# Optimization experiments

Hardware: AMD Instinct MI355X
Metric: run time of the kernel (lower is better)

## Reference

```python
import jax, jax.numpy as jnp
from jax import lax

D_MODEL = 2048
BATCH = 2
SEQ = 4096
DEPTH = 1
DEC_BATCH = 8
DEC_SEQ = 4
PAST_LEN = 16384

HEAD_DIM = 128
MIX_WIDTH = D_MODEL
CONV_CH = D_MODEL // 4
ATTN_WIDTH = MIX_WIDTH - CONV_CH
N_ATTN_HEADS = ATTN_WIDTH // HEAD_DIM
DILATION_GROUPS = ((128, 1), (512, 4), (2048, 16))
HEADS_PER_GROUP = N_ATTN_HEADS // len(DILATION_GROUPS)
CONV_K = 31
FFN_HIDDEN = ((8 * D_MODEL + 2) // 3 + 255) // 256 * 256
ROPE_THETA = 10000.0
DEEPNORM_ALPHA = (2.0 * DEPTH) ** 0.25
DEEPNORM_BETA = (8.0 * DEPTH) ** -0.25
LN_EPS = 1e-5
Q_BLOCK = 128
ATTN_SCALE = HEAD_DIM ** -0.5
W_IN_COLS = 3 * ATTN_WIDTH + 2 * CONV_CH
SPLITS = (ATTN_WIDTH, 2 * ATTN_WIDTH, 3 * ATTN_WIDTH, 3 * ATTN_WIDTH + CONV_CH)


def _layer_norm(x, g, b):
    xf = x.astype(jnp.float32)
    mu = jnp.mean(xf, axis=-1, keepdims=True)
    var = jnp.mean(jnp.square(xf - mu), axis=-1, keepdims=True)
    return ((xf - mu) * lax.rsqrt(var + LN_EPS) * g.astype(jnp.float32) + b.astype(jnp.float32)).astype(x.dtype)


def _rope(x, pos):
    half = HEAD_DIM // 2
    inv = ROPE_THETA ** (-jnp.arange(half, dtype=jnp.float32) / half)
    ang = pos.astype(jnp.float32)[:, None] * inv[None, :]
    cos = jnp.cos(ang)[:, None, :]
    sin = jnp.sin(ang)[:, None, :]
    x1 = x[..., :half].astype(jnp.float32)
    x2 = x[..., half:].astype(jnp.float32)
    return jnp.concatenate([x1 * cos - x2 * sin, x2 * cos + x1 * sin], axis=-1).astype(x.dtype)


def _attend(s, v, spec):
    m = jnp.max(s, axis=-1, keepdims=True)
    e = jnp.exp(s - m)
    den = jnp.sum(e, axis=-1, keepdims=True)
    out = jnp.einsum(spec, (e / den).astype(v.dtype), v)
    lse = (m + jnp.log(den))[..., 0]
    return out, lse


def _dilated_prompt(q, k, v, window, dilation):
    B, S, H, Dh = q.shape
    L = S // dilation
    nk = window // dilation
    n_blk = -(-L // Q_BLOCK)
    Lp = n_blk * Q_BLOCK

    def to_classes(t):
        return t.reshape(B, L, dilation, H, Dh).transpose(0, 2, 1, 3, 4)

    qb = jnp.pad(to_classes(q), ((0, 0), (0, 0), (0, Lp - L), (0, 0), (0, 0)))
    qb = qb.reshape(B, dilation, n_blk, Q_BLOCK, H, Dh)
    kpad = ((0, 0), (0, 0), (nk, Lp - L), (0, 0), (0, 0))
    kc = jnp.pad(to_classes(k), kpad)
    vc = jnp.pad(to_classes(v), kpad)
    blk = jnp.arange(n_blk)[:, None]
    idx = blk * Q_BLOCK + jnp.arange(Q_BLOCK + nk)[None, :]
    kb = kc[:, :, idx]
    vb = vc[:, :, idx]
    s = jnp.einsum('brnqhe,brnkhe->brnhqk', qb, kb).astype(jnp.float32) * ATTN_SCALE
    qq = jnp.arange(Q_BLOCK)[:, None]
    kk = jnp.arange(Q_BLOCK + nk)[None, :]
    dist = qq - kk + nk
    kidx = blk[:, :, None] * Q_BLOCK + kk[None] - nk
    valid = (dist >= 0)[None] & (dist <= nk)[None] & (kidx >= 0)
    s = jnp.where(valid[None, None, :, None], s, -jnp.inf)
    out, lse = _attend(s, vb, 'brnhqk,brnkhe->brnqhe')
    out = out.reshape(B, dilation, Lp, H, Dh)[:, :, :L].transpose(0, 2, 1, 3, 4).reshape(B, S, H, Dh)
    lse = lse.transpose(0, 1, 2, 4, 3).reshape(B, dilation, Lp, H)[:, :, :L]
    lse = lse.transpose(0, 2, 1, 3).reshape(B, S, H)
    return out, lse


def _dilated_sample(q, k_hist, v_hist, window, dilation):
    B, T, H, Dh = q.shape
    buf = k_hist.shape[1] - T
    nk = window // dilation
    idx = buf + jnp.arange(T)[:, None] - dilation * jnp.arange(nk + 1)[None, :]
    valid = idx >= 0
    idx = jnp.maximum(idx, 0)
    kg = k_hist[:, idx]
    vg = v_hist[:, idx]
    s = jnp.einsum('bthe,btjhe->bhtj', q, kg).astype(jnp.float32) * ATTN_SCALE
    s = jnp.where(valid[None, None], s, -jnp.inf)
    out, lse = _attend(s, vg, 'bhtj,btjhe->bthe')
    return out, lse.transpose(0, 2, 1)


def _layer(x, pos, kv_bufs, conv_buf, w_in, w_out, conv_w, conv_b, conv_ln_g, conv_ln_b,
           ln1_g, ln1_b, w_gate, w_up, w_down, ln2_g, ln2_b):
    B, T, _ = x.shape
    h = jnp.einsum('btd,de->bte', x, w_in)
    q, k, v, a, g = jnp.split(h, SPLITS, axis=-1)
    q = _rope(q.reshape(B, T, N_ATTN_HEADS, HEAD_DIM), pos)
    k = _rope(k.reshape(B, T, N_ATTN_HEADS, HEAD_DIM), pos)
    v = v.reshape(B, T, N_ATTN_HEADS, HEAD_DIM)

    outs, lses, new_kv = [], [], []
    for gi, (window, dilation) in enumerate(DILATION_GROUPS):
        hs = slice(gi * HEADS_PER_GROUP, (gi + 1) * HEADS_PER_GROUP)
        qg, kg, vg = q[:, :, hs], k[:, :, hs], v[:, :, hs]
        kv_new = jnp.stack([kg, vg], axis=2)
        if kv_bufs is None:
            o, l = _dilated_prompt(qg, kg, vg, window, dilation)
            keep = min(window, T)
            new_kv.append(kv_new[:, T - keep:])
        else:
            kv_hist = jnp.concatenate([kv_bufs[gi], kv_new], axis=1)
            o, l = _dilated_sample(qg, kv_hist[:, :, 0], kv_hist[:, :, 1], window, dilation)
            new_kv.append(kv_hist[:, T:])
        outs.append(o)
        lses.append(l)
    alpha = jax.nn.softmax(jnp.stack(lses, axis=0), axis=0)
    attn = jnp.concatenate([o * alpha[i][..., None].astype(o.dtype) for i, o in enumerate(outs)], axis=2)
    attn = attn.reshape(B, T, ATTN_WIDTH)

    u = a * jax.nn.sigmoid(g)
    if conv_buf is None:
        conv_buf = jnp.zeros((B, CONV_K - 1, CONV_CH), u.dtype)
    u_hist = jnp.concatenate([conv_buf, u], axis=1)
    c = lax.conv_general_dilated(u_hist, conv_w[:, None, :].astype(u.dtype), (1,), 'VALID',
                                 dimension_numbers=('NWC', 'WIO', 'NWC'),
                                 feature_group_count=CONV_CH) + conv_b
    c = jax.nn.silu(_layer_norm(c, conv_ln_g, conv_ln_b))
    new_conv = u_hist[:, -(CONV_K - 1):]

    mix = jnp.einsum('bte,ed->btd', jnp.concatenate([attn, c], axis=-1), w_out)
    x1 = _layer_norm(DEEPNORM_ALPHA * x + mix, ln1_g, ln1_b)
    f = jax.nn.silu(jnp.einsum('btd,df->btf', x1, w_gate)) * jnp.einsum('btd,df->btf', x1, w_up)
    f = jnp.einsum('btf,fd->btd', f, w_down)
    x2 = _layer_norm(DEEPNORM_ALPHA * x1 + f, ln2_g, ln2_b)
    return x2, new_kv, new_conv


def setup_inputs(seed: int = 0) -> dict:
    key = jax.random.key(seed)
    ks = jax.random.split(key, 20)
    f32 = jnp.float32
    nrm = lambda k, shape: jax.random.normal(k, shape, f32)
    bufs = [min(w, PAST_LEN) for (w, _) in DILATION_GROUPS]
    kv_shape = lambda n: (DEPTH, DEC_BATCH, n, 2, HEADS_PER_GROUP, HEAD_DIM)
    col_scale = jnp.concatenate([jnp.ones((2 * ATTN_WIDTH,), f32),
                                 jnp.full((ATTN_WIDTH + CONV_CH,), DEEPNORM_BETA, f32),
                                 jnp.ones((CONV_CH,), f32)])
    return {
        'x_prompt': nrm(ks[0], (BATCH, SEQ, D_MODEL)),
        'x_sample': nrm(ks[1], (DEC_BATCH, DEC_SEQ, D_MODEL)),
        'cache_kv_w128': nrm(ks[2], kv_shape(bufs[0])),
        'cache_kv_w512': nrm(ks[3], kv_shape(bufs[1])),
        'cache_kv_w2048': nrm(ks[4], kv_shape(bufs[2])),
        'state_conv': 0.5 * nrm(ks[5], (DEPTH, DEC_BATCH, CONV_K - 1, CONV_CH)),
        'w_in': nrm(ks[6], (DEPTH, D_MODEL, W_IN_COLS)) * D_MODEL ** -0.5 * col_scale,
        'w_out': nrm(ks[7], (DEPTH, MIX_WIDTH, D_MODEL)) * MIX_WIDTH ** -0.5 * DEEPNORM_BETA,
        'conv_w': nrm(ks[8], (DEPTH, CONV_K, CONV_CH)) * CONV_K ** -0.5,
        'conv_b': 0.01 * nrm(ks[9], (DEPTH, CONV_CH)),
        'conv_ln_g': 1.0 + 0.01 * nrm(ks[10], (DEPTH, CONV_CH)),
        'conv_ln_b': 0.01 * nrm(ks[11], (DEPTH, CONV_CH)),
        'ln1_g': 1.0 + 0.01 * nrm(ks[12], (DEPTH, D_MODEL)),
        'ln1_b': 0.01 * nrm(ks[13], (DEPTH, D_MODEL)),
        'w_gate': nrm(ks[14], (DEPTH, D_MODEL, FFN_HIDDEN)) * D_MODEL ** -0.5 * DEEPNORM_BETA,
        'w_up': nrm(ks[15], (DEPTH, D_MODEL, FFN_HIDDEN)) * D_MODEL ** -0.5 * DEEPNORM_BETA,
        'w_down': nrm(ks[16], (DEPTH, FFN_HIDDEN, D_MODEL)) * FFN_HIDDEN ** -0.5 * DEEPNORM_BETA,
        'ln2_g': 1.0 + 0.01 * nrm(ks[17], (DEPTH, D_MODEL)),
        'ln2_b': 0.01 * nrm(ks[18], (DEPTH, D_MODEL)),
    }


def reference(x_prompt, x_sample, cache_kv_w128, cache_kv_w512, cache_kv_w2048, state_conv,
              w_in, w_out, conv_w, conv_b, conv_ln_g, conv_ln_b, ln1_g, ln1_b,
              w_gate, w_up, w_down, ln2_g, ln2_b):
    pos_p = jnp.arange(x_prompt.shape[1], dtype=jnp.int32)
    pos_s = PAST_LEN + jnp.arange(x_sample.shape[1], dtype=jnp.int32)
    xp, xs = x_prompt, x_sample
    kvp = [[], [], []]
    kvs = [[], [], []]
    convp, convs = [], []
    for l in range(DEPTH):
        params = (w_in[l], w_out[l], conv_w[l], conv_b[l], conv_ln_g[l], conv_ln_b[l],
                  ln1_g[l], ln1_b[l], w_gate[l], w_up[l], w_down[l], ln2_g[l], ln2_b[l])
        xp, nkv_p, nconv_p = _layer(xp, pos_p, None, None, *params)
        bufs = (cache_kv_w128[l], cache_kv_w512[l], cache_kv_w2048[l])
        xs, nkv_s, nconv_s = _layer(xs, pos_s, bufs, state_conv[l], *params)
        for gi in range(len(DILATION_GROUPS)):
            kvp[gi].append(nkv_p[gi])
            kvs[gi].append(nkv_s[gi])
        convp.append(nconv_p)
        convs.append(nconv_s)
    y_prompt, y_sample = xp, xs
    new_kv_w128_prompt = jnp.stack(kvp[0], axis=0)
    new_kv_w512_prompt = jnp.stack(kvp[1], axis=0)
    new_kv_w2048_prompt = jnp.stack(kvp[2], axis=0)
    new_conv_prompt = jnp.stack(convp, axis=0)
    new_kv_w128_sample = jnp.stack(kvs[0], axis=0)
    new_kv_w512_sample = jnp.stack(kvs[1], axis=0)
    new_kv_w2048_sample = jnp.stack(kvs[2], axis=0)
    new_conv_sample = jnp.stack(convs, axis=0)
    return (y_prompt, y_sample, new_kv_w128_prompt, new_kv_w512_prompt, new_kv_w2048_prompt, new_conv_prompt,
            new_kv_w128_sample, new_kv_w512_sample, new_kv_w2048_sample, new_conv_sample)
```

## Files before the change

kernel.hip:

```cpp
#include <hip/hip_runtime.h>
#include <hip/hip_cooperative_groups.h>
#include <cstdio>
namespace cg = cooperative_groups;

#define LAS __attribute__((address_space(3)))
typedef unsigned short bf16_t;
typedef short bf16x8 __attribute__((ext_vector_type(8)));
typedef short bf16x4 __attribute__((ext_vector_type(4)));
typedef float f32x4 __attribute__((ext_vector_type(4)));
typedef unsigned u32x4 __attribute__((ext_vector_type(4)));
typedef unsigned u32x2 __attribute__((ext_vector_type(2)));

constexpr int DM = 2048, SEQ = 4096, MP = 8192, MS = 32, MT = MP + MS, MPAD = 8448;
constexpr int AW = 1536, CCH = 512, NIN = 5632, FH = 5632;
constexpr float ALPHA = 1.189207115002721f;
constexpr float LN_EPS = 1e-5f;
constexpr float QSCALE = 0.08838834764831845f * 1.4426950408889634f;

constexpr size_t O_KVP0 = (size_t)MT * DM;
constexpr size_t O_KVP1 = O_KVP0 + 2 * 128 * 1024;
constexpr size_t O_KVP2 = O_KVP1 + 2 * 512 * 1024;
constexpr size_t O_CONVP = O_KVP2 + 2 * 2048 * 1024;
constexpr size_t O_KVS0 = O_CONVP + 2 * 30 * 512;
constexpr size_t O_KVS1 = O_KVS0 + 8 * 128 * 1024;
// ... 10 lines not shown
constexpr size_t WS_R1 = WS_LSE + (size_t)MPAD * 12 * 4;
constexpr size_t WS_XB = WS_R1;
constexpr size_t WS_Q = WS_XB + (size_t)MPAD * DM * 2;
constexpr size_t WS_K = WS_Q + (size_t)MPAD * AW * 2;
constexpr size_t WS_V = WS_K + (size_t)MPAD * AW * 2;
constexpr size_t WS_U = WS_V + (size_t)MPAD * AW * 2;
constexpr size_t WS_R1END = WS_U + (size_t)MPAD * CCH * 4;
constexpr size_t WS_H = WS_R1;
constexpr size_t WS_AO = WS_R1END;
constexpr size_t WS_Z1 = WS_AO + (size_t)MPAD * DM * 2;
constexpr size_t WS_BAR = WS_Z1 + (size_t)MPAD * DM * 4;
constexpr size_t WS_END = WS_BAR + 16384;
static_assert((size_t)MPAD * FH * 2 <= WS_R1END - WS_R1, "H alias");

struct Params {
    const float *xp, *xs, *c0, *c1, *c2, *sconv, *w_in, *w_out, *conv_w, *conv_b, *cln_g, *cln_b, *ln1_g, *ln1_b, *w_gate, *w_up, *w_down, *ln2_g, *ln2_b;
    float* out; unsigned char* ws;
};

__device__ __forceinline__ unsigned cvt_pk_bf16(float lo, float hi) { unsigned r; asm volatile("v_cvt_pk_bf16_f32 %0, %1, %2" : "=v"(r) : "v"(lo), "v"(hi)); return r; }
__device__ __forceinline__ float bf2f(unsigned short b) { return __uint_as_float(((unsigned)b) << 16); }
__device__ __forceinline__ u32x2 pack4(f32x4 v) { u32x2 r; r.x = cvt_pk_bf16(v[0], v[1]); r.y = cvt_pk_bf16(v[2], v[3]); return r; }
__device__ __forceinline__ u32x4 pack8(f32x4 a, f32x4 b) { u32x4 r; r.x = cvt_pk_bf16(a[0], a[1]); r.y = cvt_pk_bf16(a[2], a[3]); r.z = cvt_pk_bf16(b[0], b[1]); r.w = cvt_pk_bf16(b[2], b[3]); return r; }
__device__ __forceinline__ float wave_sum(float v) {
#pragma unroll
    for (int o = 1; o < 64; o <<= 1) v += __shfl_xor(v, o);
    return v;
}
__device__ __forceinline__ float wave_max(float v) {
#pragma unroll
    for (int o = 1; o < 64; o <<= 1) v = fmaxf(v, __shfl_xor(v, o));
    return v;
}
__device__ __forceinline__ float fast_sigmoid(float g) { return 1.0f / (1.0f + __expf(-g)); }

#define XB_TMO      128
#define XB_XCNT(j)  (256  + 64 * (j))
#define XB_XSUB(j)  (1280 + 64 * (j))
#define XB_XGEN(j)  (2304 + 64 * (j))
#define XB_TOP      3328
#define XB_TOPGEN   3392
#define XCD_BAR_WORDS 3456
#define XB_SPIN_CAP (1u << 18)
__device__ __forceinline__ unsigned xb_ld(unsigned* p)              { return __hip_atomic_load(p, __ATOMIC_RELAXED, __HIP_MEMORY_SCOPE_AGENT); }
__device__ __forceinline__ unsigned xb_add(unsigned* p, unsigned v) { return __hip_atomic_fetch_add(p, v, __ATOMIC_RELAXED, __HIP_MEMORY_SCOPE_AGENT); }
__device__ __forceinline__ unsigned xb_xcc_id() { return (unsigned)__builtin_amdgcn_s_getreg((3 << 11) | 20) & 0xFu; }
#define XB_SPIN(cond, bar) do { unsigned _sp = 0; while (cond) { __builtin_amdgcn_s_sleep(1); \
    if ((++_sp & 255u) == 0u) { if (xb_ld(&(bar)[XB_TMO])) break; if (_sp > XB_SPIN_CAP) { atomicAdd(&(bar)[XB_TMO], 1u); break; } } } } while (0)
struct XcdBarrier { unsigned* bar; unsigned x; volatile LAS unsigned* st; };
__device__ __forceinline__ XcdBarrier xcd_barrier_post(unsigned* bar, volatile LAS unsigned* st) {
    XcdBarrier b; b.bar = bar; b.x = xb_xcc_id(); b.st = st;
    if (threadIdx.x == 0) (void)xb_add(&bar[XB_XCNT(b.x)], 1u);
    return b;
}
__device__ __forceinline__ void xcd_barrier_complete(unsigned* bar, unsigned x, unsigned& nloc, unsigned& nx) {
    const unsigned G = gridDim.x * gridDim.y * gridDim.z;
    unsigned sum, cnt, mine, sp = 0u;
    for (;;) {
        sum = 0u; cnt = 0u; mine = 0u;
#pragma unroll
        for (unsigned j = 0; j < 16; ++j) { const unsigned c = xb_ld(&bar[XB_XCNT(j)]); sum += c; cnt += (c > 0u) ? 1u : 0u; mine = (j == x) ? c : mine; }
        if (sum == G) break;
        __builtin_amdgcn_s_sleep(1);
        if ((++sp & 255u) == 0u) { if (xb_ld(&bar[XB_TMO])) break; if (sp > XB_SPIN_CAP) { atomicAdd(&bar[XB_TMO], 1u); break; } }
    }
    nloc = mine > 0u ? mine : 1u; nx = cnt > 0u ? cnt : 1u;
// ... 184 lines not shown
                            const int hk = hq - 12;
                            bf16_t* dst = Kb + (size_t)r * AW + hk * 128 + col;
                            *(u32x2*)dst = pack4(o1); *(u32x2*)(dst + 64) = pack4(o2);
                            bool ok; float* o = kv_out_ptr(out, r, hk >> 2, ok);
                            if (ok) { o += (hk & 3) * 128 + col; *(f32x4*)o = o1; *(f32x4*)(o + 64) = o2; }
                        }
                    }
                } else if (pn < 18) {
                    const int col = 32 * wc + 8 * fq;
#pragma unroll
                    for (int bj = 0; bj < 2; ++bj) {
                        const int hv = 2 * (pn - 12) + bj;
                        const f32x4 v0 = acc[ai][bj][m][0], v1 = acc[ai][bj][m][1];
                        *(u32x4*)(Vb + (size_t)r * AW + hv * 128 + col) = pack8(v0, v1);
                        bool ok; float* o = kv_out_ptr(out, r, hv >> 2, ok);
                        if (ok) { o += 512 + (hv & 3) * 128 + col; *(f32x4*)o = v0; *(f32x4*)(o + 4) = v1; }
                    }
                } else {
                    const int ch = 128 * (pn - 18) + 32 * wc + 8 * fq;
                    f32x4 u0, u1;
#pragma unroll
                    for (int e = 0; e < 4; ++e) { u0[e] = acc[ai][0][m][0][e] * fast_sigmoid(acc[ai][1][m][0][e]); u1[e] = acc[ai][0][m][1][e] * fast_sigmoid(acc[ai][1][m][1][e]); }
                    float* up = U + (size_t)r * CCH + ch;
                    *(f32x4*)up = u0; *(f32x4*)(up + 4) = u1;
                    float* o = nullptr;
                    if (r < MP) { const int b = r >> 12, t = r & 4095; if (t >= SEQ - 30) o = out + O_CONVP + ((size_t)(b * 30 + t - (SEQ - 30))) * CCH + ch; }
                    else if (r < MT) { const int b = (r - MP) >> 2, t = (r - MP) & 3; o = out + O_CONVS + ((size_t)(b * 30 + 26 + t)) * CCH + ch; }
                    if (o) { *(f32x4*)o = u0; *(f32x4*)(o + 4) = u1; }
                }
            }
    }
};
struct EpiOut {
    const float *xp, *xs; float* Z;
    __device__ __forceinline__ void operator()(const f32x4 (&acc)[2][2][4][2], const Unit& u, int wr, int wc, int fr, int fq) const {
#pragma unroll
        for (int ai = 0; ai < 2; ++ai)
#pragma unroll
            for (int m = 0; m < 4; ++m) {
                const int r = u.pm * 256 + ai * 128 + wr * 64 + m * 16 + fr;
                const float* xrow = r < MP ? xp + (size_t)r * DM : (r < MT ? xs + (size_t)(r - MP) * DM : nullptr);
#pragma unroll
                for (int bj = 0; bj < 2; ++bj)
#pragma unroll
                    for (int n = 0; n < 2; ++n) {
                        const int col = u.pn * 256 + bj * 128 + wc * 32 + n * 16 + 4 * fq;
                        f32x4 xv = {0.f, 0.f, 0.f, 0.f}; if (xrow) xv = *(const f32x4*)(xrow + col);
                        *(f32x4*)(Z + (size_t)r * DM + col) = xv * ALPHA + acc[ai][bj][m][n];
                    }
            }
    }
};
struct EpiGU {
    bf16_t* H;
    __device__ __forceinline__ void operator()(const f32x4 (&acc)[2][2][4][2], const Unit& u, int wr, int wc, int fr, int fq) const {
#pragma unroll
        for (int ai = 0; ai < 2; ++ai)
#pragma unroll
            for (int m = 0; m < 4; ++m) {
                const int r = u.pm * 256 + ai * 128 + wr * 64 + m * 16 + fr;
                const int col = 128 * u.pn + 32 * wc + 8 * fq;
                f32x4 h0, h1;
#pragma unroll
                for (int e = 0; e < 4; ++e) {
                    const float g0 = acc[ai][0][m][0][e], g1 = acc[ai][0][m][1][e];
                    h0[e] = g0 * fast_sigmoid(g0) * acc[ai][1][m][0][e]; h1[e] = g1 * fast_sigmoid(g1) * acc[ai][1][m][1][e];
                }
                *(u32x4*)(H + (size_t)r * FH + col) = pack8(h0, h1);
            }
    }
};
struct EpiNull {
    float* Z;
    __device__ __forceinline__ void operator()(const f32x4 (&acc)[2][2][4][2], const Unit& u, int wr, int wc, int fr, int fq) const {
        float s = 0.f;
#pragma unroll
        for (int ai = 0; ai < 2; ++ai)
#pragma unroll
            for (int bj = 0; bj < 2; ++bj)
#pragma unroll
                for (int m = 0; m < 4; ++m)
#pragma unroll
                    for (int n = 0; n < 2; ++n) s += acc[ai][bj][m][n][0] + acc[ai][bj][m][n][1] + acc[ai][bj][m][n][2] + acc[ai][bj][m][n][3];
        if (s != s) Z[threadIdx.x] = s;
    }
};
struct EpiDown {
    const float* X1; float* Y;
    __device__ __forceinline__ void operator()(const f32x4 (&acc)[2][2][4][2], const Unit& u, int wr, int wc, int fr, int fq) const {
#pragma unroll
        for (int ai = 0; ai < 2; ++ai)
#pragma unroll
            for (int m = 0; m < 4; ++m) {
                const int r = u.pm * 256 + ai * 128 + wr * 64 + m * 16 + fr;
                if (r < MT) {
#pragma unroll
                    for (int bj = 0; bj < 2; ++bj)
#pragma unroll
                        for (int n = 0; n < 2; ++n) {
                            const int col = u.pn * 256 + bj * 128 + wc * 32 + n * 16 + 4 * fq;
                            const f32x4 xv = *(const f32x4*)(X1 + (size_t)r * DM + col);
                            *(f32x4*)(Y + (size_t)r * DM + col) = xv * ALPHA + acc[ai][bj][m][n];
                        }
                }
            }
    }
};

template <int KSTEPS>
__device__ __forceinline__ void skinny_gemm(LAS unsigned char* lds, const bf16_t* A, const bf16_t* Bt, const float* resid, float* dst) {
    constexpr int K = 8 * 32 * KSTEPS;
    const int tid = threadIdx.x, w = tid >> 6, lane = tid & 63, fr = lane & 15, fq = lane >> 4;
    for (int item = blockIdx.x; item < 256; item += gridDim.x) {
        const int rh = item & 1, cb = item >> 1;
        const bf16_t* ap = A + (size_t)(rh * 16 + fr) * K + w * (32 * KSTEPS) + 8 * fq;
        const bf16_t* bp = Bt + (size_t)(cb * 16 + fr) * K + w * (32 * KSTEPS) + 8 * fq;
        f32x4 acc = {0.f, 0.f, 0.f, 0.f};
#pragma unroll (KSTEPS > 11 ? 11 : KSTEPS)
        for (int s = 0; s < KSTEPS; ++s) { const bf16x8 a = *(const bf16x8*)(ap + 32 * s), bb = *(const bf16x8*)(bp + 32 * s); acc = __builtin_amdgcn_mfma_f32_16x16x32_bf16(bb, a, acc, 0, 0, 0); }
        *(LAS f32x4*)(lds + (w * 64 + lane) * 16) = acc;
        __syncthreads();
        if (w == 0) {
            f32x4 sum = *(const LAS f32x4*)(lds + lane * 16);
#pragma unroll
            for (int ww = 1; ww < 8; ++ww) sum = sum + *(const LAS f32x4*)(lds + (ww * 64 + lane) * 16);
            const size_t o = (size_t)(rh * 16 + fr) * DM + cb * 16 + 4 * fq;
            *(f32x4*)(dst + o) = *(const f32x4*)(resid + o) * ALPHA + sum;
        }
        __syncthreads();
    }
}

__device__ __forceinline__ int perm8(int s) { return 8 * ((s >> 2) & 3) + 4 * ((s >> 4) & 1) + (s & 3); }
__device__ __forceinline__ int src_col_in(int np) {
    const int pn = np >> 8, bj = (np >> 7) & 1, s = np & 127;
    if (pn < 12) { const int wc = s >> 5, n = (s >> 4) & 1, q4 = s & 15; return (2 * pn + bj) * 128 + 64 * n + 16 * wc + q4; }
    if (pn < 18) return (2 * pn + bj) * 128 + (s & ~31) + perm8(s & 31);
    return (bj ? 5120 : 4608) + 128 * (pn - 18) + (s & ~31) + perm8(s & 31);
}
__device__ __forceinline__ void cvt_unit(const float* W, int ldw, int K, int srccol, bf16_t* Bt, int nrow, int k0, int oct) {
    const float* src = W + (size_t)(k0 + 8 * oct) * ldw + srccol;
    f32x4 v[8];
#pragma unroll
    for (int j = 0; j < 8; ++j) v[j] = *(const f32x4*)(src + (size_t)j * ldw);
#pragma unroll
    for (int e = 0; e < 4; ++e) {
        u32x4 o; o.x = cvt_pk_bf16(v[0][e], v[1][e]); o.y = cvt_pk_bf16(v[2][e], v[3][e]); o.z = cvt_pk_bf16(v[4][e], v[5][e]); o.w = cvt_pk_bf16(v[6][e], v[7][e]);
        *(u32x4*)(Bt + (size_t)(nrow + e) * K + k0 + 8 * oct) = o;
    }
}
__device__ __forceinline__ void phase_convert(const Params& p, LAS unsigned char* lds) {
    const int tid = threadIdx.x, G = gridDim.x, bid = blockIdx.x;
    unsigned char* ws = p.ws;
    { bf16_t* Xb = (bf16_t*)(ws + WS_XB);
      for (size_t i = (size_t)bid * 512 + tid; i < (size_t)MT * DM / 8; i += (size_t)G * 512) {
          const size_t e = i * 8; const float* src = e < (size_t)MP * DM ? p.xp + e : p.xs + (e - (size_t)MP * DM);
          const f32x4 a = *(const f32x4*)src, b = *(const f32x4*)(src + 4);
          *(u32x4*)(Xb + e) = pack8(a, b); } }
    { float* rope = (float*)(ws + WS_ROPE);
      for (int i = bid * 512 + tid; i < 4100 * 64; i += G * 512) {
          const int pr = i >> 6, k = i & 63; const double pos = pr < 4096 ? (double)pr : (double)(16384 + pr - 4096);
          const double inv = exp2(-(double)k * (13.287712379549449 / 64.0));
          double sn, cs; sincos(pos * inv, &sn, &cs);
          rope[2 * i] = (float)cs; rope[2 * i + 1] = (float)sn; } }
    { const int lane = tid & 63, grp = lane >> 3, oct = lane & 7, gw = bid * 8 + (tid >> 6), NW = G * 8;
      constexpr int NB_IN = NIN / 32, NB_OUT = DM / 32, NB_GU = 2 * FH / 32, NB_D = DM / 32;
      constexpr int U_IN = NB_IN * (DM / 64), U_OUT = NB_OUT * (DM / 64), U_GU = NB_GU * (DM / 64), U_D = NB_D * (FH / 64);
      for (int it = gw; it < U_IN + U_OUT + U_GU + U_D; it += NW) {
          int r = it;
          if (r < U_IN) { const int nb = r % NB_IN, kb = r / NB_IN, np = nb * 32 + 4 * grp; cvt_unit(p.w_in, NIN, DM, src_col_in(np), (bf16_t*)(ws + WS_WIN), np, kb * 64, oct); continue; }
          r -= U_IN;
          if (r < U_OUT) { const int nb = r % NB_OUT, kb = r / NB_OUT, np = nb * 32 + 4 * grp; cvt_unit(p.w_out, DM, DM, np, (bf16_t*)(ws + WS_WOUT), np, kb * 64, oct); continue; }
          r -= U_OUT;
          if (r < U_GU) { const int nb = r % NB_GU, kb = r / NB_GU, np = nb * 32 + 4 * grp, pn = np >> 8, bj = (np >> 7) & 1, sl = np & 127;
              cvt_unit(bj ? p.w_up : p.w_gate, FH, DM, 128 * pn + (sl & ~31) + perm8(sl & 31), (bf16_t*)(ws + WS_WGU), np, kb * 64, oct); continue; }
          r -= U_GU;
          { const int nb = r % NB_D, kb = r / NB_D, np = nb * 32 + 4 * grp; cvt_unit(p.w_down, DM, FH, np, (bf16_t*)(ws + WS_WD), np, kb * 64, oct); }
      } }
    { const size_t gt = (size_t)bid * 512 + tid, gs = (size_t)G * 512;
      for (int gi = 0; gi < 3; ++gi) {
          const int buf = 128 << (2 * gi); const float* src = gi == 0 ? p.c0 : (gi == 1 ? p.c1 : p.c2);
          float* dst = p.out + (gi == 0 ? O_KVS0 : (gi == 1 ? O_KVS1 : O_KVS2));
          const size_t per_b = (size_t)(buf - 4) * 256;
          for (size_t i = gt; i < 8 * per_b; i += gs) { const size_t b = i / per_b, o = i % per_b;
              ((f32x4*)dst)[b * buf * 256 + o] = ((const f32x4*)src)[b * buf * 256 + 4 * 256 + o]; } }
      const size_t per_b = 26 * 128;
      for (size_t i = gt; i < 8 * per_b; i += gs) { const size_t b = i / per_b, o = i % per_b;
          ((f32x4*)(p.out + O_CONVS))[b * 30 * 128 + o] = ((const f32x4*)p.sconv)[b * 30 * 128 + 4 * 128 + o]; } }
}

__device__ __forceinline__ unsigned off_b(unsigned row, unsigned ch) { return 256u * row + 16u * (ch ^ (((row & 3) << 2) | ((row >> 2) & 3))); }

__device__ __forceinline__ void attn_prompt_item(const Params& p, LAS unsigned char* lds, int item) {
    const int tid = threadIdx.x, w = tid >> 6, lane = tid & 63, fr = lane & 15, fq = lane >> 4;
    const int blk = item & 31, hs = (item >> 5) & 3, g = (item >> 7) % 3, b = item / 384;
    const int dsh = 2 * g, d = 1 << dsh, rcls = blk & (d - 1), n = blk >> dsh, head = g * 4 + hs;
    const bf16_t* Qb = (const bf16_t*)(p.ws + WS_Q); const bf16_t* Kb = (const bf16_t*)(p.ws + WS_K); const bf16_t* Vb = (const bf16_t*)(p.ws + WS_V);
    bf16_t* AO = (bf16_t*)(p.ws + WS_AO); float* LSE = (float*)(p.ws + WS_LSE);
    {
        const int ch = tid & 15, r0 = tid >> 4;
        u32x4 kv[8], vv[8];
#pragma unroll
        for (int i = 0; i < 8; ++i) {
            const int row = r0 + 32 * i, j = 128 * (n - 1) + row;
            kv[i] = (u32x4){0u, 0u, 0u, 0u}; vv[i] = kv[i];
            if (j >= 0) { const size_t gi = ((size_t)(b * SEQ + j * d + rcls)) * AW + head * 128 + ch * 8; kv[i] = *(const u32x4*)(Kb + gi); vv[i] = *(const u32x4*)(Vb + gi); }
        }
#pragma unroll
        for (int i = 0; i < 8; ++i) { const int row = r0 + 32 * i; *(LAS u32x4*)(lds + off_b(row, ch)) = kv[i]; *(LAS u32x4*)(lds + 65536 + off_b(row, ch)) = vv[i]; }
    }
    const int qi = 16 * w + fr;
    const size_t qrow = (size_t)(b * SEQ + (128 * n + qi) * d + rcls);
    bf16x8 qf[4];
#pragma unroll
    for (int ks = 0; ks < 4; ++ks) qf[ks] = *(const bf16x8*)(Qb + qrow * AW + head * 128 + 32 * ks + 8 * fq);
    __syncthreads();
    f32x4 s[9];
#pragma unroll
    for (int tt = 0; tt < 9; ++tt) {
        const int T = w + tt; s[tt] = (f32x4){0.f, 0.f, 0.f, 0.f};
#pragma unroll
        for (int ks = 0; ks < 4; ++ks) { const bf16x8 kf = *(const LAS bf16x8*)(lds + off_b(16 * T + fr, 4 * ks + fq)); s[tt] = __builtin_amdgcn_mfma_f32_16x16x32_bf16(kf, qf[ks], s[tt], 0, 0, 0); }
    }
// ... 125 lines not shown
    }
    LAS float* ct = (LAS float*)lds;
#pragma unroll
    for (int t = 0; t < 32; ++t) ct[t * CCH + ch] = acc[t];
    __syncthreads();
    {
        const int w = tid >> 6, lane = tid & 63;
        bf16_t* AO = (bf16_t*)(p.ws + WS_AO);
        const int ntok = samp ? 4 : 32;
        for (int tt = 0; tt < 4; ++tt) {
            const int t = 4 * w + tt;
            if (t < ntok) {
                float x[8]; float sm = 0.f;
#pragma unroll
                for (int i = 0; i < 8; ++i) { x[i] = ct[t * CCH + lane + 64 * i]; sm += x[i]; }
                const float mean = wave_sum(sm) * (1.0f / CCH); float s2 = 0.f;
#pragma unroll
                for (int i = 0; i < 8; ++i) { x[i] -= mean; s2 += x[i] * x[i]; }
                const float rstd = rsqrtf(wave_sum(s2) * (1.0f / CCH) + LN_EPS);
                const size_t row = samp ? (size_t)MP + b * 4 + t : (size_t)b * SEQ + t0 + t;
#pragma unroll
                for (int i = 0; i < 8; ++i) { const int c = lane + 64 * i; float y = x[i] * rstd * p.cln_g[c] + p.cln_b[c]; y = y * fast_sigmoid(y);
                    AO[row * DM + AW + c] = (bf16_t)(cvt_pk_bf16(y, 0.f) & 0xffffu); }
            }
        }
    }
    __syncthreads();
}

__device__ __forceinline__ void phase_mixers(const Params& p, LAS unsigned char* lds) {
    constexpr int N_AP = 2 * 3 * 4 * 32, N_AS = 8 * 12, N_CV = 256 + 8;
    const int G = gridDim.x;
    for (int it = blockIdx.x; it < N_AP; it += G) attn_prompt_item(p, lds, it);
    for (int it = (blockIdx.x + N_AS) % G; it < N_AS; it += G) attn_sample_item(p, lds, it);
    for (int it = blockIdx.x; it < N_CV; it += G) conv_item(p, lds, it);
}

__device__ __forceinline__ void phase_alpha(const Params& p) {
    bf16_t* AO = (bf16_t*)(p.ws + WS_AO); const float* LSE = (const float*)(p.ws + WS_LSE);
    for (size_t i = (size_t)blockIdx.x * 512 + threadIdx.x; i < (size_t)MT * 12 * 16; i += (size_t)gridDim.x * 512) {
        const int c = (int)(i & 15), s = (int)((i >> 4) % 12); const size_t row = i / 192;
        const int g = s >> 2, hs = s & 3;
        const float l0 = LSE[row * 12 + hs], l1 = LSE[row * 12 + 4 + hs], l2 = LSE[row * 12 + 8 + hs];
        const float mx = fmaxf(l0, fmaxf(l1, l2));
        const float e0 = __builtin_amdgcn_exp2f(l0 - mx), e1 = __builtin_amdgcn_exp2f(l1 - mx), e2 = __builtin_amdgcn_exp2f(l2 - mx);
        const float al = (g == 0 ? e0 : (g == 1 ? e1 : e2)) / (e0 + e1 + e2);
        u32x4* ptr = (u32x4*)(AO + row * DM + s * 128 + c * 8);
        u32x4 v = *ptr;
#pragma unroll
        for (int k = 0; k < 4; ++k) { const float lo = __uint_as_float(v[k] << 16) * al, hi = __uint_as_float(v[k] & 0xffff0000u) * al; v[k] = cvt_pk_bf16(lo, hi); }
        *ptr = v;
    }
}

__device__ __forceinline__ void phase_ln(const float* src, float* dstf, bf16_t* dstb, const float* gam, const float* bet) {
    const int lane = threadIdx.x & 63, gw = blockIdx.x * 8 + (threadIdx.x >> 6), NW = gridDim.x * 8;
    f32x4 gv[8], bv[8];
#pragma unroll
    for (int j = 0; j < 8; ++j) { gv[j] = *(const f32x4*)(gam + 4 * lane + 256 * j); bv[j] = *(const f32x4*)(bet + 4 * lane + 256 * j); }
    for (int r = gw; r < MT; r += NW) {
        const float* xr = src + (size_t)r * DM + 4 * lane;
        f32x4 v[8]; float sm = 0.f;
#pragma unroll
        for (int j = 0; j < 8; ++j) { v[j] = *(const f32x4*)(xr + 256 * j); sm += (v[j][0] + v[j][1]) + (v[j][2] + v[j][3]); }
        const float mean = wave_sum(sm) * (1.0f / DM); float s2 = 0.f;
#pragma unroll
        for (int j = 0; j < 8; ++j) { v[j] = v[j] - mean; s2 += (v[j][0] * v[j][0] + v[j][1] * v[j][1]) + (v[j][2] * v[j][2] + v[j][3] * v[j][3]); }
        const float rstd = rsqrtf(wave_sum(s2) * (1.0f / DM) + LN_EPS);
#pragma unroll
        for (int j = 0; j < 8; ++j) {
            const f32x4 y = v[j] * rstd * gv[j] + bv[j];
            if (dstf) *(f32x4*)(dstf + (size_t)r * DM + 4 * lane + 256 * j) = y;
            if (dstb) *(u32x2*)(dstb + (size_t)r * DM + 4 * lane + 256 * j) = pack4(y);
        }
    }
}

constexpr int REP0 = 1, REP2 = 1, REPG = 1, PROBE_NULLGU = 0, REPMASK = 0, NSYNC_PROBE = 0;
template <int MASK>
__global__ void __launch_bounds__(512, 2) fwd_kernel(Params p) {
    extern __shared__ __attribute__((aligned(16))) unsigned char shm[];
    LAS unsigned char* lds = (LAS unsigned char*)shm;
    unsigned char* ws = p.ws;
    __shared__ uint4 xb_words;
    if (threadIdx.x == 0) xb_words = make_uint4(0u, 0u, 0u, 0u);
    __syncthreads();
    const XcdBarrier xb = xcd_barrier_post((unsigned*)(ws + WS_BAR), (volatile LAS unsigned*)&xb_words);
    if (p.out == nullptr) cg::this_grid().sync();
#define GSYNC() xcd_barrier(xb)
#define PH(k) if constexpr ((MASK >> (k)) & 1)
#define SYNC(k) if constexpr (((MASK >> (k)) & 1) && (MASK & ((1 << (k)) - 1))) GSYNC();
    PH(0) for (int rep = 0; rep < REP0; ++rep) { phase_convert(p, lds); if (rep + 1 < REP0) GSYNC(); }
    SYNC(1)
    PH(1) { Gemm g{(const bf16_t*)(ws + WS_XB), (const bf16_t*)(ws + WS_WIN), MPAD, NIN, DM}; StaticOrder S; S.init(MPAD, NIN, gridDim.x, blockIdx.x);
            EpiIn E{(bf16_t*)(ws + WS_Q), (bf16_t*)(ws + WS_K), (bf16_t*)(ws + WS_V), (float*)(ws + WS_U), (const float*)(ws + WS_ROPE), p.out};
            gemm_phase(lds, g, S, E); if constexpr ((REPMASK >> 1) & 1) { GSYNC(); gemm_phase(lds, g, S, E); } }
    SYNC(2)
    PH(2) { phase_mixers(p, lds); if constexpr (REP2 == 2) { GSYNC(); phase_mixers(p, lds); } }
    SYNC(3)
    PH(3) phase_alpha(p);
    SYNC(4)
    PH(4) { skinny_gemm<8>(lds, (const bf16_t*)(ws + WS_AO) + (size_t)MP * DM, (const bf16_t*)(ws + WS_WOUT), p.xs, (float*)(ws + WS_Z1) + (size_t)MP * DM);
            Gemm g{(const bf16_t*)(ws + WS_AO), (const bf16_t*)(ws + WS_WOUT), MP, DM, DM}; StaticOrder S; S.init(MP, DM, gridDim.x, blockIdx.x);
            EpiOut E{p.xp, p.xs, (float*)(ws + WS_Z1)}; gemm_phase(lds, g, S, E); if constexpr ((REPMASK >> 4) & 1) { GSYNC(); gemm_phase(lds, g, S, E); } }
    SYNC(5)
    PH(5) phase_ln((const float*)(ws + WS_Z1), (float*)(ws + WS_Z1), (bf16_t*)(ws + WS_AO), p.ln1_g, p.ln1_b);
    SYNC(6)
    PH(6) { Gemm g{(const bf16_t*)(ws + WS_AO), (const bf16_t*)(ws + WS_WGU), MPAD, 2 * FH, DM}; StaticOrder S; S.init(MPAD, 2 * FH, gridDim.x, blockIdx.x);
            if constexpr (PROBE_NULLGU) { EpiNull EN{(float*)(ws + WS_LSE)}; gemm_phase(lds, g, S, EN); GSYNC(); }
            EpiGU E{(bf16_t*)(ws + WS_H)}; gemm_phase(lds, g, S, E); if constexpr ((REPMASK >> 6) & 1) { GSYNC(); gemm_phase(lds, g, S, E); } }
    SYNC(7)
    PH(7) { skinny_gemm<22>(lds, (const bf16_t*)(ws + WS_H) + (size_t)MP * FH, (const bf16_t*)(ws + WS_WD), (const float*)(ws + WS_Z1) + (size_t)MP * DM, p.out + (size_t)MP * DM);
            Gemm g{(const bf16_t*)(ws + WS_H), (const bf16_t*)(ws + WS_WD), MP, DM, FH}; StaticOrder S; S.init(MP, DM, gridDim.x, blockIdx.x);
            EpiDown E{(const float*)(ws + WS_Z1), p.out}; gemm_phase(lds, g, S, E); if constexpr ((REPMASK >> 7) & 1) { GSYNC(); gemm_phase(lds, g, S, E); } }
    SYNC(8)
    PH(8) phase_ln(p.out, p.out, nullptr, p.ln2_g, p.ln2_b);
    if constexpr (NSYNC_PROBE > 0) { for (int i = 0; i < NSYNC_PROBE; ++i) GSYNC(); }
#undef PH
#undef SYNC
}

#ifndef N_LAUNCH_MODE
#define N_LAUNCH_MODE 1
#endif
template <int MASK> static void launch_plain(const Params& p, int grid, hipStream_t stream) {
    static bool attr = false;
    if (!attr) { (void)hipFuncSetAttribute((const void*)fwd_kernel<MASK>, hipFuncAttributeMaxDynamicSharedMemorySize, STAGE_BYTES); attr = true; }
    hipLaunchKernelGGL(fwd_kernel<MASK>, dim3(grid), dim3(512), STAGE_BYTES, stream, p);
}
extern "C" void kernel_launch(void* const* d_in, const int* in_sizes, int n_in, void* d_out, int out_size, void* d_ws, size_t ws_size, hipStream_t stream) {
    static int grid = 0;
    if (grid == 0) {
        if (n_in != 19 || (size_t)out_size != O_END || ws_size < WS_END) { fprintf(stderr, "kernel_launch: unexpected shapes: n_in %d out %d ws %zu (need %zu)\n", n_in, out_size, ws_size, (size_t)WS_END); grid = -1; return; }
        int dev = 0, cus = 0, per_cu = 0;
        (void)hipGetDevice(&dev); (void)hipDeviceGetAttribute(&cus, hipDeviceAttributeMultiprocessorCount, dev);
#if N_LAUNCH_MODE == 1
        if (hipFuncSetAttribute((const void*)fwd_kernel<0x1FF>, hipFuncAttributeMaxDynamicSharedMemorySize, STAGE_BYTES) != hipSuccess) { fprintf(stderr, "kernel_launch: hipFuncSetAttribute failed\n"); grid = -1; return; }
        if (hipOccupancyMaxActiveBlocksPerMultiprocessor(&per_cu, (const void*)fwd_kernel<0x1FF>, 512, STAGE_BYTES) != hipSuccess || per_cu < 1) { fprintf(stderr, "kernel_launch: occupancy query failed (%d)\n", per_cu); (void)hipGetLastError(); }
#endif
        grid = cus;
        fprintf(stderr, "kernel_launch: grid %d (per_cu %d)\n", grid, per_cu);
    }
    if (grid < 0) return;
    Params p{};
    p.xp = (const float*)d_in[0]; p.xs = (const float*)d_in[1]; p.c0 = (const float*)d_in[2]; p.c1 = (const float*)d_in[3]; p.c2 = (const float*)d_in[4]; p.sconv = (const float*)d_in[5];
    p.w_in = (const float*)d_in[6]; p.w_out = (const float*)d_in[7]; p.conv_w = (const float*)d_in[8]; p.conv_b = (const float*)d_in[9]; p.cln_g = (const float*)d_in[10]; p.cln_b = (const float*)d_in[11];
    p.ln1_g = (const float*)d_in[12]; p.ln1_b = (const float*)d_in[13]; p.w_gate = (const float*)d_in[14]; p.w_up = (const float*)d_in[15]; p.w_down = (const float*)d_in[16]; p.ln2_g = (const float*)d_in[17]; p.ln2_b = (const float*)d_in[18];
// ... 12 lines not shown
```

Baseline: 1.087 ms.

## Keep residual in bf16, defer weight conversion and cache copies into GEMM tail slack

Reads the residual from the bf16 copy of x and keeps the post-attention residual Z1 in bf16 across the out-projection, first LayerNorm and down-projection. LN1 now runs in place on bf16 and feeds the gate/up GEMM directly. Weight conversion for the out and down projections moves from the first phase into idle blocks of the input-projection GEMM's last wave, and the KV/conv cache copies move into the gate/up GEMM tail using nontemporal loads and stores. This cuts fp32 traffic and fills idle tail blocks, but adds bf16 rounding on the residual path and permutes column order via perm8.

Result: faster. 1.015 ms (-6.6%).

```diff
diff --git a/kernel.hip b/kernel.hip
--- a/kernel.hip
+++ b/kernel.hip
@@ -66,6 +66,7 @@
     for (int o = 1; o < 64; o <<= 1) v = fmaxf(v, __shfl_xor(v, o));
     return v;
 }
+__device__ __forceinline__ int perm8(int s) { return 8 * ((s >> 2) & 3) + 4 * ((s >> 4) & 1) + (s & 3); }
 __device__ __forceinline__ float fast_sigmoid(float g) { return 1.0f / (1.0f + __expf(-g)); }
 
 #define XB_TMO      128
@@ -316,22 +317,22 @@
     }
 };
 struct EpiOut {
-    const float *xp, *xs; float* Z;
+    const bf16_t* Xb; bf16_t* Z;
     __device__ __forceinline__ void operator()(const f32x4 (&acc)[2][2][4][2], const Unit& u, int wr, int wc, int fr, int fq) const {
 #pragma unroll
         for (int ai = 0; ai < 2; ++ai)
 #pragma unroll
             for (int m = 0; m < 4; ++m) {
                 const int r = u.pm * 256 + ai * 128 + wr * 64 + m * 16 + fr;
-                const float* xrow = r < MP ? xp + (size_t)r * DM : (r < MT ? xs + (size_t)(r - MP) * DM : nullptr);
-#pragma unroll
-                for (int bj = 0; bj < 2; ++bj)
-#pragma unroll
-                    for (int n = 0; n < 2; ++n) {
-                        const int col = u.pn * 256 + bj * 128 + wc * 32 + n * 16 + 4 * fq;
-                        f32x4 xv = {0.f, 0.f, 0.f, 0.f}; if (xrow) xv = *(const f32x4*)(xrow + col);
-                        *(f32x4*)(Z + (size_t)r * DM + col) = xv * ALPHA + acc[ai][bj][m][n];
-                    }
+#pragma unroll
+                for (int bj = 0; bj < 2; ++bj) {
+                    const size_t o = (size_t)r * DM + u.pn * 256 + bj * 128 + wc * 32 + 8 * fq;
+                    const u32x4 xv = *(const u32x4*)(Xb + o);
+                    f32x4 z0, z1;
+#pragma unroll
+                    for (int k = 0; k < 2; ++k) { z0[2 * k] = __uint_as_float(xv[k] << 16); z0[2 * k + 1] = __uint_as_float(xv[k] & 0xffff0000u); z1[2 * k] = __uint_as_float(xv[2 + k] << 16); z1[2 * k + 1] = __uint_as_float(xv[2 + k] & 0xffff0000u); }
+                    *(u32x4*)(Z + o) = pack8(z0 * ALPHA + acc[ai][bj][m][0], z1 * ALPHA + acc[ai][bj][m][1]);
+                }
             }
     }
 };
@@ -370,29 +371,28 @@
     }
 };
 struct EpiDown {
-    const float* X1; float* Y;
+    const bf16_t* X1; float* Y;
     __device__ __forceinline__ void operator()(const f32x4 (&acc)[2][2][4][2], const Unit& u, int wr, int wc, int fr, int fq) const {
 #pragma unroll
         for (int ai = 0; ai < 2; ++ai)
 #pragma unroll
             for (int m = 0; m < 4; ++m) {
                 const int r = u.pm * 256 + ai * 128 + wr * 64 + m * 16 + fr;
-                if (r < MT) {
-#pragma unroll
-                    for (int bj = 0; bj < 2; ++bj)
-#pragma unroll
-                        for (int n = 0; n < 2; ++n) {
-                            const int col = u.pn * 256 + bj * 128 + wc * 32 + n * 16 + 4 * fq;
-                            const f32x4 xv = *(const f32x4*)(X1 + (size_t)r * DM + col);
-                            *(f32x4*)(Y + (size_t)r * DM + col) = xv * ALPHA + acc[ai][bj][m][n];
-                        }
+#pragma unroll
+                for (int bj = 0; bj < 2; ++bj) {
+                    const size_t o = (size_t)r * DM + u.pn * 256 + bj * 128 + wc * 32 + 8 * fq;
+                    const u32x4 xv = *(const u32x4*)(X1 + o);
+                    f32x4 z0, z1;
+#pragma unroll
+                    for (int k = 0; k < 2; ++k) { z0[2 * k] = __uint_as_float(xv[k] << 16); z0[2 * k + 1] = __uint_as_float(xv[k] & 0xffff0000u); z1[2 * k] = __uint_as_float(xv[2 + k] << 16); z1[2 * k + 1] = __uint_as_float(xv[2 + k] & 0xffff0000u); }
+                    *(f32x4*)(Y + o) = z0 * ALPHA + acc[ai][bj][m][0]; *(f32x4*)(Y + o + 4) = z1 * ALPHA + acc[ai][bj][m][1];
                 }
             }
     }
 };
 
-template <int KSTEPS>
-__device__ __forceinline__ void skinny_gemm(LAS unsigned char* lds, const bf16_t* A, const bf16_t* Bt, const float* resid, float* dst) {
+template <int KSTEPS, bool DST_BF16>
+__device__ __forceinline__ void skinny_gemm(LAS unsigned char* lds, const bf16_t* A, const bf16_t* Bt, const bf16_t* resid, void* dst) {
     constexpr int K = 8 * 32 * KSTEPS;
     const int tid = threadIdx.x, w = tid >> 6, lane = tid & 63, fr = lane & 15, fq = lane >> 4;
     for (int item = blockIdx.x; item < 256; item += gridDim.x) {
@@ -408,14 +408,17 @@
             f32x4 sum = *(const LAS f32x4*)(lds + lane * 16);
 #pragma unroll
             for (int ww = 1; ww < 8; ++ww) sum = sum + *(const LAS f32x4*)(lds + (ww * 64 + lane) * 16);
-            const size_t o = (size_t)(rh * 16 + fr) * DM + cb * 16 + 4 * fq;
-            *(f32x4*)(dst + o) = *(const f32x4*)(resid + o) * ALPHA + sum;
+            const int slot = cb * 16 + 4 * fq, col = (slot & ~31) + perm8(slot & 31);
+            const size_t o = (size_t)(rh * 16 + fr) * DM + col;
+            const u32x2 xv = *(const u32x2*)(resid + o);
+            f32x4 z; z[0] = __uint_as_float(xv[0] << 16); z[1] = __uint_as_float(xv[0] & 0xffff0000u); z[2] = __uint_as_float(xv[1] << 16); z[3] = __uint_as_float(xv[1] & 0xffff0000u);
+            z = z * ALPHA + sum;
+            if (DST_BF16) *(u32x2*)((bf16_t*)dst + o) = pack4(z); else *(f32x4*)((float*)dst + o) = z;
         }
         __syncthreads();
     }
 }
 
-__device__ __forceinline__ int perm8(int s) { return 8 * ((s >> 2) & 3) + 4 * ((s >> 4) & 1) + (s & 3); }
 __device__ __forceinline__ int src_col_in(int np) {
     const int pn = np >> 8, bj = (np >> 7) & 1, s = np & 127;
     if (pn < 12) { const int wc = s >> 5, n = (s >> 4) & 1, q4 = s & 15; return (2 * pn + bj) * 128 + 64 * n + 16 * wc + q4; }
@@ -432,6 +435,39 @@
         u32x4 o; o.x = cvt_pk_bf16(v[0][e], v[1][e]); o.y = cvt_pk_bf16(v[2][e], v[3][e]); o.z = cvt_pk_bf16(v[4][e], v[5][e]); o.w = cvt_pk_bf16(v[6][e], v[7][e]);
         *(u32x4*)(Bt + (size_t)(nrow + e) * K + k0 + 8 * oct) = o;
     }
+}
+constexpr int NB_IN = NIN / 32, NB_OUT = DM / 32, NB_GU = 2 * FH / 32, NB_D = DM / 32;
+constexpr int U_IN = NB_IN * (DM / 64), U_OUT = NB_OUT * (DM / 64), U_GU = NB_GU * (DM / 64), U_D = NB_D * (FH / 64);
+__device__ __forceinline__ void cvt_range(const Params& p, int u0, int u1, int gw, int NW) {
+    unsigned char* ws = p.ws;
+    const int lane = threadIdx.x & 63, grp = lane >> 3, oct = lane & 7;
+    for (int it = u0 + gw; it < u1; it += NW) {
+        int r = it;
+        if (r < U_IN) { const int nb = r % NB_IN, kb = r / NB_IN, np = nb * 32 + 4 * grp; cvt_unit(p.w_in, NIN, DM, src_col_in(np), (bf16_t*)(ws + WS_WIN), np, kb * 64, oct); continue; }
+        r -= U_IN;
+        if (r < U_OUT) { const int nb = r % NB_OUT, kb = r / NB_OUT, np = nb * 32 + 4 * grp; cvt_unit(p.w_out, DM, DM, (np & ~31) + perm8(np & 31), (bf16_t*)(ws + WS_WOUT), np, kb * 64, oct); continue; }
+        r -= U_OUT;
+        if (r < U_GU) { const int nb = r % NB_GU, kb = r / NB_GU, np = nb * 32 + 4 * grp, pn = np >> 8, bj = (np >> 7) & 1, sl = np & 127;
+            cvt_unit(bj ? p.w_up : p.w_gate, FH, DM, 128 * pn + (sl & ~31) + perm8(sl & 31), (bf16_t*)(ws + WS_WGU), np, kb * 64, oct); continue; }
+        r -= U_GU;
+        { const int nb = r % NB_D, kb = r / NB_D, np = nb * 32 + 4 * grp; cvt_unit(p.w_down, DM, FH, (np & ~31) + perm8(np & 31), (bf16_t*)(ws + WS_WD), np, kb * 64, oct); }
+    }
+}
+__device__ __forceinline__ void copy_rows(const f32x4* src, f32x4* dst, size_t per_b, size_t bstride, size_t soff, size_t gt, size_t gs) {
+    const size_t n = 8 * per_b;
+    for (size_t i0 = gt; i0 < n; i0 += 8 * gs) {
+        f32x4 v[8];
+#pragma unroll
+        for (int u = 0; u < 8; ++u) { const size_t i = i0 + (size_t)u * gs; if (i < n) { const size_t b = i / per_b, o = i - b * per_b; v[u] = __builtin_nontemporal_load(src + b * bstride + soff + o); } }
+#pragma unroll
+        for (int u = 0; u < 8; ++u) { const size_t i = i0 + (size_t)u * gs; if (i < n) { const size_t b = i / per_b, o = i - b * per_b; __builtin_nontemporal_store(v[u], dst + b * bstride + o); } }
+    }
+}
+__device__ __forceinline__ void copy_caches(const Params& p, size_t gt, size_t gs) {
+    copy_rows((const f32x4*)p.c2, (f32x4*)(p.out + O_KVS2), (size_t)(2048 - 4) * 256, (size_t)2048 * 256, 4 * 256, gt, gs);
+    copy_rows((const f32x4*)p.c1, (f32x4*)(p.out + O_KVS1), (size_t)(512 - 4) * 256, (size_t)512 * 256, 4 * 256, gt, gs);
+    copy_rows((const f32x4*)p.c0, (f32x4*)(p.out + O_KVS0), (size_t)(128 - 4) * 256, (size_t)128 * 256, 4 * 256, gt, gs);
+    copy_rows((const f32x4*)p.sconv, (f32x4*)(p.out + O_CONVS), (size_t)26 * 128, (size_t)30 * 128, 4 * 128, gt, gs);
 }
 __device__ __forceinline__ void phase_convert(const Params& p, LAS unsigned char* lds) {
     const int tid = threadIdx.x, G = gridDim.x, bid = blockIdx.x;
@@ -447,32 +483,12 @@
           const double inv = exp2(-(double)k * (13.287712379549449 / 64.0));
           double sn, cs; sincos(pos * inv, &sn, &cs);
           rope[2 * i] = (float)cs; rope[2 * i + 1] = (float)sn; } }
-    { const int lane = tid & 63, grp = lane >> 3, oct = lane & 7, gw = bid * 8 + (tid >> 6), NW = G * 8;
-      constexpr int NB_IN = NIN / 32, NB_OUT = DM / 32, NB_GU = 2 * FH / 32, NB_D = DM / 32;
-      constexpr int U_IN = NB_IN * (DM / 64), U_OUT = NB_OUT * (DM / 64), U_GU = NB_GU * (DM / 64), U_D = NB_D * (FH / 64);
-      for (int it = gw; it < U_IN + U_OUT + U_GU + U_D; it += NW) {
-          int r = it;
-          if (r < U_IN) { const int nb = r % NB_IN, kb = r / NB_IN, np = nb * 32 + 4 * grp; cvt_unit(p.w_in, NIN, DM, src_col_in(np), (bf16_t*)(ws + WS_WIN), np, kb * 64, oct); continue; }
-          r -= U_IN;
-          if (r < U_OUT) { const int nb = r % NB_OUT, kb = r / NB_OUT, np = nb * 32 + 4 * grp; cvt_unit(p.w_out, DM, DM, np, (bf16_t*)(ws + WS_WOUT), np, kb * 64, oct); continue; }
-          r -= U_OUT;
-          if (r < U_GU) { const int nb = r % NB_GU, kb = r / NB_GU, np = nb * 32 + 4 * grp, pn = np >> 8, bj = (np >> 7) & 1, sl = np & 127;
-              cvt_unit(bj ? p.w_up : p.w_gate, FH, DM, 128 * pn + (sl & ~31) + perm8(sl & 31), (bf16_t*)(ws + WS_WGU), np, kb * 64, oct); continue; }
-          r -= U_GU;
-          { const int nb = r % NB_D, kb = r / NB_D, np = nb * 32 + 4 * grp; cvt_unit(p.w_down, DM, FH, np, (bf16_t*)(ws + WS_WD), np, kb * 64, oct); }
-      } }
-    { const size_t gt = (size_t)bid * 512 + tid, gs = (size_t)G * 512;
-      for (int gi = 0; gi < 3; ++gi) {
-          const int buf = 128 << (2 * gi); const float* src = gi == 0 ? p.c0 : (gi == 1 ? p.c1 : p.c2);
-          float* dst = p.out + (gi == 0 ? O_KVS0 : (gi == 1 ? O_KVS1 : O_KVS2));
-          const size_t per_b = (size_t)(buf - 4) * 256;
-          for (size_t i = gt; i < 8 * per_b; i += gs) { const size_t b = i / per_b, o = i % per_b;
-              ((f32x4*)dst)[b * buf * 256 + o] = ((const f32x4*)src)[b * buf * 256 + 4 * 256 + o]; } }
-      const size_t per_b = 26 * 128;
-      for (size_t i = gt; i < 8 * per_b; i += gs) { const size_t b = i / per_b, o = i % per_b;
-          ((f32x4*)(p.out + O_CONVS))[b * 30 * 128 + o] = ((const f32x4*)p.sconv)[b * 30 * 128 + 4 * 128 + o]; } }
-}
-
+    { const int gw = bid * 8 + (tid >> 6), NW = G * 8;
+      cvt_range(p, 0, U_IN, gw, NW);
+      cvt_range(p, U_IN + U_OUT, U_IN + U_OUT + U_GU, gw, NW); }
+}
+
+constexpr int MIXPROBE = 0;
 __device__ __forceinline__ unsigned off_b(unsigned row, unsigned ch) { return 256u * row + 16u * (ch ^ (((row & 3) << 2) | ((row >> 2) & 3))); }
 
 __device__ __forceinline__ void attn_prompt_item(const Params& p, LAS unsigned char* lds, int item) {
@@ -664,8 +680,11 @@
     constexpr int N_AP = 2 * 3 * 4 * 32, N_AS = 8 * 12, N_CV = 256 + 8;
     const int G = gridDim.x;
     for (int it = blockIdx.x; it < N_AP; it += G) attn_prompt_item(p, lds, it);
+    if constexpr (MIXPROBE == 1) { for (int it = blockIdx.x; it < N_AP; it += G) attn_prompt_item(p, lds, it); }
     for (int it = (blockIdx.x + N_AS) % G; it < N_AS; it += G) attn_sample_item(p, lds, it);
+    if constexpr (MIXPROBE == 2) { for (int it = (blockIdx.x + N_AS) % G; it < N_AS; it += G) attn_sample_item(p, lds, it); }
     for (int it = blockIdx.x; it < N_CV; it += G) conv_item(p, lds, it);
+    if constexpr (MIXPROBE == 3) { for (int it = blockIdx.x; it < N_CV; it += G) conv_item(p, lds, it); }
 }
 
 __device__ __forceinline__ void phase_alpha(const Params& p) {
@@ -708,6 +727,30 @@
     }
 }
 
+__device__ __forceinline__ void phase_ln_bf16(bf16_t* X, const float* gam, const float* bet) {
+    const int lane = threadIdx.x & 63, gw = blockIdx.x * 8 + (threadIdx.x >> 6), NW = gridDim.x * 8;
+    for (int r = gw; r < MT; r += NW) {
+        bf16_t* xr = X + (size_t)r * DM + 8 * lane;
+        float v[32]; float sm = 0.f;
+#pragma unroll
+        for (int j = 0; j < 4; ++j) { const u32x4 q = *(const u32x4*)(xr + 512 * j);
+#pragma unroll
+            for (int k = 0; k < 4; ++k) { v[8 * j + 2 * k] = __uint_as_float(q[k] << 16); v[8 * j + 2 * k + 1] = __uint_as_float(q[k] & 0xffff0000u); sm += v[8 * j + 2 * k] + v[8 * j + 2 * k + 1]; } }
+        const float mean = wave_sum(sm) * (1.0f / DM); float s2 = 0.f;
+#pragma unroll
+        for (int i = 0; i < 32; ++i) { v[i] -= mean; s2 += v[i] * v[i]; }
+        const float rstd = rsqrtf(wave_sum(s2) * (1.0f / DM) + LN_EPS);
+#pragma unroll
+        for (int j = 0; j < 4; ++j) {
+            const f32x4 g0 = *(const f32x4*)(gam + 8 * lane + 512 * j), g1 = *(const f32x4*)(gam + 8 * lane + 512 * j + 4), b0 = *(const f32x4*)(bet + 8 * lane + 512 * j), b1 = *(const f32x4*)(bet + 8 * lane + 512 * j + 4);
+            f32x4 y0, y1;
+#pragma unroll
+            for (int k = 0; k < 4; ++k) { y0[k] = v[8 * j + k] * rstd * g0[k] + b0[k]; y1[k] = v[8 * j + 4 + k] * rstd * g1[k] + b1[k]; }
+            *(u32x4*)(xr + 512 * j) = pack8(y0, y1);
+        }
+    }
+}
+
 constexpr int REP0 = 1, REP2 = 1, REPG = 1, PROBE_NULLGU = 0, REPMASK = 0, NSYNC_PROBE = 0;
 template <int MASK>
 __global__ void __launch_bounds__(512, 2) fwd_kernel(Params p) {
@@ -726,25 +769,32 @@
     SYNC(1)
     PH(1) { Gemm g{(const bf16_t*)(ws + WS_XB), (const bf16_t*)(ws + WS_WIN), MPAD, NIN, DM}; StaticOrder S; S.init(MPAD, NIN, gridDim.x, blockIdx.x);
             EpiIn E{(bf16_t*)(ws + WS_Q), (bf16_t*)(ws + WS_K), (bf16_t*)(ws + WS_V), (float*)(ws + WS_U), (const float*)(ws + WS_ROPE), p.out};
-            gemm_phase(lds, g, S, E); if constexpr ((REPMASK >> 1) & 1) { GSYNC(); gemm_phase(lds, g, S, E); } }
+            gemm_phase(lds, g, S, E); if constexpr ((REPMASK >> 1) & 1) { GSYNC(); gemm_phase(lds, g, S, E); }
+            { const int ntile = (MPAD / 256) * (NIN / 256), G = gridDim.x, full = ntile % G;
+              if (full != 0 && (int)blockIdx.x >= full) { const int gw = ((int)blockIdx.x - full) * 8 + (threadIdx.x >> 6), NW = (G - full) * 8;
+                  cvt_range(p, U_IN, U_IN + U_OUT, gw, NW); cvt_range(p, U_IN + U_OUT + U_GU, U_IN + U_OUT + U_GU + U_D, gw, NW); }
+              else if (full == 0) { const int gw = blockIdx.x * 8 + (threadIdx.x >> 6), NW = G * 8; cvt_range(p, U_IN, U_IN + U_OUT, gw, NW); cvt_range(p, U_IN + U_OUT + U_GU, U_IN + U_OUT + U_GU + U_D, gw, NW); } } }
     SYNC(2)
     PH(2) { phase_mixers(p, lds); if constexpr (REP2 == 2) { GSYNC(); phase_mixers(p, lds); } }
     SYNC(3)
     PH(3) phase_alpha(p);
     SYNC(4)
-    PH(4) { skinny_gemm<8>(lds, (const bf16_t*)(ws + WS_AO) + (size_t)MP * DM, (const bf16_t*)(ws + WS_WOUT), p.xs, (float*)(ws + WS_Z1) + (size_t)MP * DM);
+    PH(4) { skinny_gemm<8, true>(lds, (const bf16_t*)(ws + WS_AO) + (size_t)MP * DM, (const bf16_t*)(ws + WS_WOUT), (const bf16_t*)(ws + WS_XB) + (size_t)MP * DM, (bf16_t*)(ws + WS_Z1) + (size_t)MP * DM);
             Gemm g{(const bf16_t*)(ws + WS_AO), (const bf16_t*)(ws + WS_WOUT), MP, DM, DM}; StaticOrder S; S.init(MP, DM, gridDim.x, blockIdx.x);
-            EpiOut E{p.xp, p.xs, (float*)(ws + WS_Z1)}; gemm_phase(lds, g, S, E); if constexpr ((REPMASK >> 4) & 1) { GSYNC(); gemm_phase(lds, g, S, E); } }
+            EpiOut E{(const bf16_t*)(ws + WS_XB), (bf16_t*)(ws + WS_Z1)}; gemm_phase(lds, g, S, E); if constexpr ((REPMASK >> 4) & 1) { GSYNC(); gemm_phase(lds, g, S, E); } }
     SYNC(5)
-    PH(5) phase_ln((const float*)(ws + WS_Z1), (float*)(ws + WS_Z1), (bf16_t*)(ws + WS_AO), p.ln1_g, p.ln1_b);
+    PH(5) phase_ln_bf16((bf16_t*)(ws + WS_Z1), p.ln1_g, p.ln1_b);
     SYNC(6)
-    PH(6) { Gemm g{(const bf16_t*)(ws + WS_AO), (const bf16_t*)(ws + WS_WGU), MPAD, 2 * FH, DM}; StaticOrder S; S.init(MPAD, 2 * FH, gridDim.x, blockIdx.x);
+    PH(6) { Gemm g{(const bf16_t*)(ws + WS_Z1), (const bf16_t*)(ws + WS_WGU), MPAD, 2 * FH, DM}; StaticOrder S; S.init(MPAD, 2 * FH, gridDim.x, blockIdx.x);
             if constexpr (PROBE_NULLGU) { EpiNull EN{(float*)(ws + WS_LSE)}; gemm_phase(lds, g, S, EN); GSYNC(); }
-            EpiGU E{(bf16_t*)(ws + WS_H)}; gemm_phase(lds, g, S, E); if constexpr ((REPMASK >> 6) & 1) { GSYNC(); gemm_phase(lds, g, S, E); } }
+            EpiGU E{(bf16_t*)(ws + WS_H)}; gemm_phase(lds, g, S, E); if constexpr ((REPMASK >> 6) & 1) { GSYNC(); gemm_phase(lds, g, S, E); }
+            { const int ntile = (MPAD / 256) * (2 * FH / 256), G = gridDim.x, full = ntile % G;
+              if (full != 0 && (int)blockIdx.x >= full) copy_caches(p, (size_t)((int)blockIdx.x - full) * 512 + threadIdx.x, (size_t)(G - full) * 512);
+              else if (full == 0) copy_caches(p, (size_t)blockIdx.x * 512 + threadIdx.x, (size_t)G * 512); } }
     SYNC(7)
-    PH(7) { skinny_gemm<22>(lds, (const bf16_t*)(ws + WS_H) + (size_t)MP * FH, (const bf16_t*)(ws + WS_WD), (const float*)(ws + WS_Z1) + (size_t)MP * DM, p.out + (size_t)MP * DM);
+    PH(7) { skinny_gemm<22, false>(lds, (const bf16_t*)(ws + WS_H) + (size_t)MP * FH, (const bf16_t*)(ws + WS_WD), (const bf16_t*)(ws + WS_Z1) + (size_t)MP * DM, p.out + (size_t)MP * DM);
             Gemm g{(const bf16_t*)(ws + WS_H), (const bf16_t*)(ws + WS_WD), MP, DM, FH}; StaticOrder S; S.init(MP, DM, gridDim.x, blockIdx.x);
-            EpiDown E{(const float*)(ws + WS_Z1), p.out}; gemm_phase(lds, g, S, E); if constexpr ((REPMASK >> 7) & 1) { GSYNC(); gemm_phase(lds, g, S, E); } }
+            EpiDown E{(const bf16_t*)(ws + WS_Z1), p.out}; gemm_phase(lds, g, S, E); if constexpr ((REPMASK >> 7) & 1) { GSYNC(); gemm_phase(lds, g, S, E); } }
     SYNC(8)
     PH(8) phase_ln(p.out, p.out, nullptr, p.ln2_g, p.ln2_b);
     if constexpr (NSYNC_PROBE > 0) { for (int i = 0; i < NSYNC_PROBE; ++i) GSYNC(); }
```
